# Kernel optimization log

Hardware: AMD Instinct MI355X
Metric: run time of the kernel (lower is better)

Reference implementation:

```python
import jax
import jax.numpy as jnp
from jax import lax
import numpy as np

D_MODEL = 2048
BATCH = 32
SEQ = 256
DEPTH = 2
DEC_BATCH = 8
DEC_SEQ = 4096
PAST_LEN = 512

GRID_W = 64
HEAD_DIM = 64
A_HEADS = 12
A_KV_HEADS = 4
A_GROUP = A_HEADS // A_KV_HEADS
A_WIDTH = A_HEADS * HEAD_DIM
A_KV_WIDTH = A_KV_HEADS * HEAD_DIM
A_WINDOW = 128
A_BLOCK = 128
B_WIDTH = 512
HYENA_ORDER = 2
HYENA_BANDS = 16
HYENA_EMB = 1 + 2 * HYENA_BANDS
HYENA_HIDDEN = 64
SHORT_CONV = 3
C_HEADS = 12
C_WIDTH = C_HEADS * HEAD_DIM
NA_ROWS = 8
NA_COLS = 16
Q_BLOCK = 128
ROPE_BASE = 10000.0
EPS = 1e-6
NEG_INF = -1e30
N_BRANCH = 3
IN_SPLITS = (A_WIDTH, A_KV_WIDTH, A_KV_WIDTH, A_WIDTH, 3 * B_WIDTH, B_WIDTH, 3 * C_WIDTH, C_WIDTH, N_BRANCH * D_MODEL)
IN_WIDTH = sum(IN_SPLITS)
IN_OFFSETS = tuple(int(o) for o in np.cumsum(IN_SPLITS)[:-1])


F32 = jnp.float32


def rms_norm(x, w):
    xf = x.astype(F32)
    y = xf * lax.rsqrt(jnp.mean(xf * xf, axis=-1, keepdims=True) + EPS)
    return (y * w.astype(F32)).astype(x.dtype)


def axial_rope(L):
    t = jnp.arange(L)
    row = (t // GRID_W).astype(F32)
    col = (t % GRID_W).astype(F32)
    nf = HEAD_DIM // 4
    inv = jnp.power(ROPE_BASE, -jnp.arange(nf, dtype=F32) / nf)
    ang = jnp.concatenate([row[:, None] * inv[None], col[:, None] * inv[None]], axis=-1)
    return jnp.cos(ang), jnp.sin(ang)


def apply_rope(x, cos, sin):
    xf = x.astype(F32)
    half = HEAD_DIM // 2
    x1, x2 = xf[..., :half], xf[..., half:]
    c = cos[None, :, None, :]
    s = sin[None, :, None, :]
    return jnp.concatenate([x1 * c - x2 * s, x1 * s + x2 * c], axis=-1).astype(x.dtype)


def project(x, cond, p):
    mod = jnp.matmul(jax.nn.silu(cond), p["w_ada"]) + p["b_ada"]
    shift, scale, gate = jnp.split(mod, 3, axis=-1)
    h = rms_norm(x, p["norm_w"]) * (1 + scale) + shift
    u = jnp.matmul(h, p["w_in"])
    return jnp.split(u, list(IN_OFFSETS), axis=-1), gate


def context_attn(q, k, v, sink):
    Bn, S, Hk, G, dh = q.shape
    nb = S // Q_BLOCK
    scale = dh ** -0.5
    qb = jnp.moveaxis(q.reshape(Bn, nb, Q_BLOCK, Hk, G, dh), 1, 0)

    def block(qi):
        s = jnp.einsum('bqkgd,bskd->bkgqs', qi, k, preferred_element_type=F32) * scale
        if sink is not None:
            sk = jnp.broadcast_to(sink.astype(F32)[None, :, :, None, None], s.shape[:-1] + (1,))
            pr = jax.nn.softmax(jnp.concatenate([s, sk], axis=-1), axis=-1)[..., :S]
        else:
            pr = jax.nn.softmax(s, axis=-1)
        return jnp.einsum('bkgqs,bskd->bqkgd', pr.astype(v.dtype), v)

    o = lax.map(block, qb)
    return jnp.moveaxis(o, 0, 1).reshape(Bn, S, Hk * G * dh)


def window_attn_latent(q, k, v, ctx_k, ctx_v, sink):
    Bn, L, Hk, G, dh = q.shape
    P = ctx_k.shape[1]
    nb = L // A_BLOCK
    span = A_BLOCK + 2 * A_WINDOW
    scale = dh ** -0.5
    pad = ((0, 0), (A_WINDOW, A_WINDOW), (0, 0), (0, 0))
    kp = jnp.pad(k, pad)
    vp = jnp.pad(v, pad)
    qb = jnp.moveaxis(q.reshape(Bn, nb, A_BLOCK, Hk, G, dh), 1, 0)
    sink32 = sink.astype(F32)[None, :, :, None, None]

    def block(args):
        i, qi = args
        start = i * A_BLOCK
        kb = lax.dynamic_slice_in_dim(kp, start, span, axis=1)
        vb = lax.dynamic_slice_in_dim(vp, start, span, axis=1)
        qpos = start + jnp.arange(A_BLOCK)
        kpos = start - A_WINDOW + jnp.arange(span)
        valid = (jnp.abs(qpos[:, None] - kpos[None, :]) <= A_WINDOW) & (kpos >= 0)[None, :] & (kpos < L)[None, :]
        s_loc = jnp.einsum('bqkgd,bskd->bkgqs', qi, kb, preferred_element_type=F32) * scale
        s_loc = jnp.where(valid, s_loc, NEG_INF)
        s_ctx = jnp.einsum('bqkgd,bpkd->bkgqp', qi, ctx_k, preferred_element_type=F32) * scale
        sk = jnp.broadcast_to(sink32, s_loc.shape[:-1] + (1,))
        pr = jax.nn.softmax(jnp.concatenate([s_loc, s_ctx, sk], axis=-1), axis=-1).astype(v.dtype)
        return (jnp.einsum('bkgqs,bskd->bqkgd', pr[..., :span], vb)
                + jnp.einsum('bkgqp,bpkd->bqkgd', pr[..., span:span + P], ctx_v))

    o = lax.map(block, (jnp.arange(nb), qb))
    return jnp.moveaxis(o, 0, 1).reshape(Bn, L, Hk * G * dh)


def neighborhood_attn_latent(q, k, v, ctx_k, ctx_v, rpb):
    Bn, L, H, dh = q.shape
    rows = L // GRID_W
    kr = min(NA_ROWS, rows)
    n_nb = kr * NA_COLS
    scale = dh ** -0.5
    qg = jnp.moveaxis(q.reshape(Bn, rows, GRID_W, H, dh), 1, 0)
    kg = k.reshape(Bn, rows, GRID_W, H, dh)
    vg = v.reshape(Bn, rows, GRID_W, H, dh)
    col = jnp.arange(GRID_W)
    cstart = jnp.clip(col - NA_COLS // 2, 0, GRID_W - NA_COLS)
    col_idx = cstart[:, None] + jnp.arange(NA_COLS)[None, :]
    dcol = col_idx - col[:, None] + (NA_COLS - 1)
    rpb32 = rpb.astype(F32)

    def row_block(args):
        r, qr = args
        rstart = jnp.clip(r - NA_ROWS // 2, 0, rows - kr)
        kband = lax.dynamic_slice_in_dim(kg, rstart, kr, axis=1)
        vband = lax.dynamic_slice_in_dim(vg, rstart, kr, axis=1)
        kn = kband[:, :, col_idx]
        vn = vband[:, :, col_idx]
        drow = rstart + jnp.arange(kr) - r + (NA_ROWS - 1)
        bias = rpb32[:, drow[None, :, None], dcol[:, None, :]]
        s_nb = jnp.einsum('bwhd,brwjhd->bhwrj', qr, kn, preferred_element_type=F32) * scale + bias[None]
        s_nb = s_nb.reshape(Bn, H, GRID_W, n_nb)
        s_ctx = jnp.einsum('bwhd,bphd->bhwp', qr, ctx_k, preferred_element_type=F32) * scale
        pr = jax.nn.softmax(jnp.concatenate([s_nb, s_ctx], axis=-1), axis=-1).astype(v.dtype)
        p_nb = pr[..., :n_nb].reshape(Bn, H, GRID_W, kr, NA_COLS)
        return (jnp.einsum('bhwrj,brwjhd->bwhd', p_nb, vn)
                + jnp.einsum('bhwp,bphd->bwhd', pr[..., n_nb:], ctx_v))

    o = lax.map(row_block, (jnp.arange(rows), qg))
    return jnp.moveaxis(o, 0, 1).reshape(Bn, L, H * dh)


def hyena_spectrum(L, p):
    t = jnp.arange(L, dtype=F32) / L
    bands = 2.0 * jnp.pi * jnp.arange(1, HYENA_BANDS + 1, dtype=F32)
    ang = t[:, None] * bands[None, :]
    feats = jnp.concatenate([t[:, None], jnp.sin(ang), jnp.cos(ang)], axis=-1)
    freq = p["hy_freq"].astype(F32)
    z = jnp.sin(freq[0] * (feats @ p["hy_w1"].astype(F32) + p["hy_b1"].astype(F32)))
    z = jnp.sin(freq[1] * (z @ p["hy_w2"].astype(F32) + p["hy_b2"].astype(F32)))
    h = (z @ p["hy_w3"].astype(F32)).reshape(L, HYENA_ORDER, 2, B_WIDTH)
    h = h * jnp.exp(-jnp.abs(p["hy_decay"].astype(F32))[None] * t[:, None, None, None])
    fwd, bwd = h[:, :, 0], h[:, :, 1]
    two = jnp.concatenate([fwd, jnp.zeros((1, HYENA_ORDER, B_WIDTH), F32), bwd[:0:-1]], axis=0)
    return jnp.fft.rfft(two, axis=0)


def fft_conv(u, spec, skip):
    L = u.shape[1]
    uf = u.astype(F32)
    y = jnp.fft.irfft(jnp.fft.rfft(uf, n=2 * L, axis=1) * spec[None], n=2 * L, axis=1)[:, :L]
    return (y + uf * skip.astype(F32)).astype(u.dtype)


def short_conv(u, w, b):
    L = u.shape[1]
    half = SHORT_CONV // 2
    up = jnp.pad(u, ((0, 0), (half, SHORT_CONV - 1 - half), (0, 0)))
    y = b
    for j in range(SHORT_CONV):
        y = y + up[:, j:j + L] * w[j]
    return y


def hyena_mix(u, p):
    L = u.shape[1]
    spec = hyena_spectrum(L, p)
    u = short_conv(u, p["hy_conv_w"], p["hy_conv_b"])
    v, x1, x2 = jnp.split(u, 3, axis=-1)
    z = x1 * fft_conv(v, spec[:, 0], p["hy_skip"][0])
    return x2 * fft_conv(z, spec[:, 1], p["hy_skip"][1])


def merge_branches(ya, ag, yb, bg, yc, cg, mg, p):
    ga, gb, gc = jnp.split(mg, N_BRANCH, axis=-1)
    m = (jax.nn.sigmoid(ga) * jnp.matmul(ya * jax.nn.silu(ag), p["w_up_a"])
         + jax.nn.sigmoid(gb) * jnp.matmul(yb * jax.nn.silu(bg), p["w_up_b"])
         + jax.nn.sigmoid(gc) * jnp.matmul(yc * jax.nn.silu(cg), p["w_up_c"]))
    return jnp.matmul(m, p["w_out"])


def context_layer(x, cond, p):
    Bn, S, _ = x.shape
    (aq, ak, av, ag, bu, bg, cqkv, cg, mg), gate = project(x, cond, p)
    aq = aq.reshape(Bn, S, A_KV_HEADS, A_GROUP, HEAD_DIM)
    ak = ak.reshape(Bn, S, A_KV_HEADS, HEAD_DIM)
    av = av.reshape(Bn, S, A_KV_HEADS, HEAD_DIM)
    ya = context_attn(aq, ak, av, p["a_sink"].reshape(A_KV_HEADS, A_GROUP))
    yb = hyena_mix(bu, p)
    cq, ck, cv = jnp.split(cqkv, 3, axis=-1)
    cq = cq.reshape(Bn, S, C_HEADS, 1, HEAD_DIM)
    ck = ck.reshape(Bn, S, C_HEADS, HEAD_DIM)
    cv = cv.reshape(Bn, S, C_HEADS, HEAD_DIM)
    yc = context_attn(cq, ck, cv, None)
    out = merge_branches(ya, ag, yb, bg, yc, cg, mg, p)
    return x + gate * out, ak, av, ck, cv


def latent_layer(x, cond, ctx_ak, ctx_av, ctx_ck, ctx_cv, p):
    Bn, L, _ = x.shape
    (aq, ak, av, ag, bu, bg, cqkv, cg, mg), gate = project(x, cond, p)
    cos, sin = axial_rope(L)
    aq = apply_rope(aq.reshape(Bn, L, A_HEADS, HEAD_DIM), cos, sin).reshape(Bn, L, A_KV_HEADS, A_GROUP, HEAD_DIM)
    ak = apply_rope(ak.reshape(Bn, L, A_KV_HEADS, HEAD_DIM), cos, sin)
    av = av.reshape(Bn, L, A_KV_HEADS, HEAD_DIM)
    ya = window_attn_latent(aq, ak, av, ctx_ak, ctx_av, p["a_sink"].reshape(A_KV_HEADS, A_GROUP))
    yb = hyena_mix(bu, p)
    cq, ck, cv = jnp.split(cqkv, 3, axis=-1)
    cq = cq.reshape(Bn, L, C_HEADS, HEAD_DIM)
    ck = ck.reshape(Bn, L, C_HEADS, HEAD_DIM)
    cv = cv.reshape(Bn, L, C_HEADS, HEAD_DIM)
    yc = neighborhood_attn_latent(cq, ck, cv, ctx_ck, ctx_cv, p["c_rpb"])
    out = merge_branches(ya, ag, yb, bg, yc, cg, mg, p)
    return x + gate * out


def setup_inputs(seed: int = 0) -> dict:
    key = jax.random.key(seed)
    ks = jax.random.split(key, 32)

# ... rest of the reference not shown
```

## Files before the change

kernel.hip:

```cpp
#include <hip/hip_runtime.h>
#include <hip/hip_cooperative_groups.h>
#include <cstdio>
#include <cstdint>
namespace cg = cooperative_groups;

#define LAS __attribute__((address_space(3)))
typedef unsigned short bf16_t;
typedef short bf16x8 __attribute__((ext_vector_type(8)));
typedef float f32x4 __attribute__((ext_vector_type(4)));
typedef unsigned u32x4 __attribute__((ext_vector_type(4)));
typedef unsigned u32x2 __attribute__((ext_vector_type(2)));

constexpr int D = 2048, NCTXTOK = 8192, LLAT = 4096, LCTX = 256, PAST = 512;
constexpr int INW = 13312, U7W = 7168, MGW = 6144;
constexpr int NTHREADS = 512;
constexpr int LDS_BYTES = 131072;
constexpr size_t OUT_AK = 83886080ull, OUT_AV = 88080384ull, OUT_CK = 92274688ull, OUT_CV = 104857600ull;
constexpr size_t OFF_MOD = 4096;
constexpr size_t OFF_ROPE = OFF_MOD + 2ull * 9 * 6144 * 4;
constexpr size_t OFF_Z2 = OFF_ROPE + 8192;
constexpr size_t OFF_WTIN = OFF_Z2 + 2ull * 4352 * 64 * 4;
constexpr size_t OFF_WTUP = OFF_WTIN + 13312ull * 2048 * 2;
constexpr size_t OFF_WTOUT = OFF_WTUP + 2048ull * 2048 * 2;
constexpr size_t OFF_SPECL = OFF_WTOUT + 2048ull * 2048 * 2;
// ... 405 lines not shown
        }
        for (int it = blockIdx.x; it < 64; it += gridDim.x) {
            const int o = it >> 5, c0 = (it & 31) * 16;
            __syncthreads();
            const int q = tid >> 5, ts = tid & 31, c = c0 + q;
            const float df = fabsf(dec[o * 1024 + c]), db = fabsf(dec[o * 1024 + 512 + c]), sk = skp[o * 512 + c];
#pragma unroll 1
            for (int i = 0; i < 8; ++i) { const int t = ts + 32 * i; const float* zr = z2 + (size_t)(4096 + t) * 64;
                float af = 0.f, ab = 0.f;
#pragma unroll 4
                for (int j = 0; j < 64; ++j) { const float z = zr[j]; af += z * w3[j * 2048 + o * 1024 + c]; ab += z * w3[j * 2048 + o * 1024 + 512 + c]; }
                const float tt = (float)t * (1.f / 256.f);
                af *= expf(-df * tt); ab *= expf(-db * tt);
                if (t == 0) { data[PHYS(q * 512)] = make_float2(af + sk, 0.f); data[PHYS(q * 512 + 256)] = make_float2(0.f, 0.f); }
                else { data[PHYS(q * 512 + t)] = make_float2(af, 0.f); data[PHYS(q * 512 + 512 - t)] = make_float2(ab, 0.f); } }
            __syncthreads();
            fft_fwd_hi(data, tw, false, tid);
            fft_mid<false>(data, nullptr, (float2*)(P.ws + OFF_SPECS) + (size_t)(o * 512 + c0) * 512, 1.f / 512.f, 0, tid);
        }
        __syncthreads();
        float* s = (float*)smem;
        for (int it = blockIdx.x; it < 4352; it += gridDim.x) {
            int r = it;
            if (r < 3328) { transpose_item(P.in[I_WIN] + (size_t)layer * 2048 * INW, INW, (bf16_t*)(P.ws + OFF_WTIN), 0, r, s, tid); continue; } r -= 3328;
            if (r < 512) { transpose_item(P.in[I_WOUT] + (size_t)layer * 2048 * 2048, 2048, (bf16_t*)(P.ws + OFF_WTOUT), 0, r, s, tid); continue; } r -= 512;
            if (r < 192) { transpose_item(P.in[I_WUA] + (size_t)layer * 768 * 2048, 2048, (bf16_t*)(P.ws + OFF_WTUP), 0, r, s, tid); continue; } r -= 192;
            if (r < 128) { transpose_item(P.in[I_WUB] + (size_t)layer * 512 * 2048, 2048, (bf16_t*)(P.ws + OFF_WTUP), 768, r, s, tid); continue; } r -= 128;
            transpose_item(P.in[I_WUC] + (size_t)layer * 768 * 2048, 2048, (bf16_t*)(P.ws + OFF_WTUP), 1280, r, s, tid);
        }
    }
    const float* nw = P.in[I_NW] + layer * D;
    for (int it = blockIdx.x; it < ck.ntok / 64; it += gridDim.x) {
#pragma unroll 1
        for (int i = 0; i < 8; ++i) {
            const int r = it * 64 + wave * 8 + i, g = ck.tok0 + r;
            const float* x = (layer == 0) ? (g < NCTXTOK ? P.in[I_XP] + (size_t)g * D : P.in[I_XS] + (size_t)(g - NCTXTOK) * D) : P.out + (size_t)g * D;
            const float* md = (const float*)(P.ws + OFF_MOD) + ((size_t)layer * 9 + cond_of(g)) * 6144;
            f32x4 v[8]; float ss = 0.f;
#pragma unroll
            for (int j = 0; j < 8; ++j) { v[j] = *(const f32x4*)(x + lane * 4 + 256 * j); ss += v[j][0] * v[j][0] + v[j][1] * v[j][1] + v[j][2] * v[j][2] + v[j][3] * v[j][3]; }
            const float rstd = rsqrtf(wave_sum(ss) * (1.f / D) + 1e-6f);
            bf16_t* h = (bf16_t*)(P.ws + OFF_H) + (size_t)r * D;
#pragma unroll
            for (int j = 0; j < 8; ++j) { const int k = lane * 4 + 256 * j; const f32x4 w = *(const f32x4*)(nw + k), sh = *(const f32x4*)(md + k), sc = *(const f32x4*)(md + 2048 + k);
                f32x4 y;
#pragma unroll
                for (int e = 0; e < 4; ++e) y[e] = v[j][e] * rstd * w[e] * (1.f + sc[e]) + sh[e];
                u32x2 o; o.x = cvt_pk_bf16(y[0], y[1]); o.y = cvt_pk_bf16(y[2], y[3]); *(u32x2*)(h + k) = o; }
        }
    }
}

__device__ __forceinline__ void hy_transpose_item(const Params& P, float* s, const int layer, const Chunk ck, int item, int tid) {
    const int tb = item >> 5, cb = item & 31, t0 = tb * 64;
    const int ctxrows = ck.nctxb * 256;
    const int Ls = (t0 < ctxrows) ? 256 : 4096; const int tin = (t0 < ctxrows) ? (t0 & 255) : ((t0 - ck.lat_row0) & 4095);
    const bool first = (tin == 0), lastb = (tin + 64 == Ls);
    const bf16_t* U = (const bf16_t*)(P.ws + OFF_U7);
    for (int idx = tid; idx < 66 * 8; idx += NTHREADS) { const int rr = idx >> 3, ch = idx & 7;
        const bool valid = !((rr == 0 && first) || (rr == 65 && lastb));
        u32x4 w = (u32x4){0u, 0u, 0u, 0u};
        if (valid) w = *(const u32x4*)(U + (size_t)(t0 - 1 + rr) * U7W + 2048 + cb * 64 + ch * 8);
        float* d = s + rr * 65 + ch * 8; d[0] = bf_lo(w.x); d[1] = bf_hi(w.x); d[2] = bf_lo(w.y); d[3] = bf_hi(w.y); d[4] = bf_lo(w.z); d[5] = bf_hi(w.z); d[6] = bf_lo(w.w); d[7] = bf_hi(w.w); }
    __syncthreads();
    const int col = tid >> 3, tch = tid & 7, cc = cb * 64 + col;
    float o[8];
    if (cb < 24) { const float* cw = P.in[I_HCW] + (size_t)layer * 3 * 1536; const float w0 = cw[cc], w1 = cw[1536 + cc], w2 = cw[3072 + cc], bb = P.in[I_HCB][layer * 1536 + cc];
#pragma unroll
        for (int i = 0; i < 8; ++i) { const int t = tch * 8 + i; o[i] = bb + w0 * s[t * 65 + col] + w1 * s[(t + 1) * 65 + col] + w2 * s[(t + 2) * 65 + col]; } }
    else {
#pragma unroll
        for (int i = 0; i < 8; ++i) { const int t = tch * 8 + i; o[i] = s[(t + 1) * 65 + col]; } }
    u32x4 w; w.x = cvt_pk_bf16(o[0], o[1]); w.y = cvt_pk_bf16(o[2], o[3]); w.z = cvt_pk_bf16(o[4], o[5]); w.w = cvt_pk_bf16(o[6], o[7]);
    *(u32x4*)((bf16_t*)(P.ws + OFF_H) + (size_t)cc * ck.ntok + t0 + tch * 8) = w;
    __syncthreads();
}

typedef short s16x4 __attribute__((ext_vector_type(4)));
__device__ __forceinline__ void attn_item(const Params& P, unsigned char* smem, const int layer, const Chunk ck, int kind, int b, int h, int qb) {
    int tid_ = threadIdx.x; asm volatile("" : "+v"(tid_));
    const int tid = tid_, lane = tid & 63, wave = tid >> 6, fr = lane & 15, fq = lane >> 4;
    bf16_t* KV = (bf16_t*)smem;
    float* rpbs = (float*)(smem + 4 * 64 * 72 * 2);
    bf16_t* U = (bf16_t*)(P.ws + OFF_U7);
    const bool lat = kind < 2, isA = (kind == 0 || kind == 2);
    const int seq_row0 = lat ? ck.lat_row0 + (b - ck.latb0) * 4096 : b * 256;
    const int q0 = qb * 128;
    const int kh = isA ? h / 3 : h;
    const int qcol = isA ? h * 64 : 4096 + h * 64, kcol = isA ? 768 + kh * 64 : 4864 + h * 64, vcol = isA ? 1024 + kh * 64 : 5632 + h * 64, gcol = isA ? 1280 + h * 64 : 6400 + h * 64;
    int lt0, nlt;
    if (kind == 0) { const int a = q0 - 128 < 0 ? 0 : q0 - 128, e = q0 + 256 > 4096 ? 4096 : q0 + 256; lt0 = a; nlt = (e - a) >> 6; }
    else if (kind == 1) { const int r0 = q0 >> 6; int rs0 = r0 - 4; rs0 = rs0 < 0 ? 0 : (rs0 > 56 ? 56 : rs0); int rs1 = r0 - 3; rs1 = rs1 < 0 ? 0 : (rs1 > 56 ? 56 : rs1); lt0 = rs0 * 64; nlt = rs1 + 8 - rs0; }
    else { lt0 = 0; nlt = 4; }
    const int nct = lat ? 8 : 0, ntiles = nct + nlt;
    const float* cK = isA ? P.in[I_CAK] : P.in[I_CCK]; const float* cV = isA ? P.in[I_CAV] : P.in[I_CCV]; const int HK = isA ? 4 : 12;
    const float2* rope = (const float2*)(P.ws + OFF_ROPE);
    const int qrow = q0 + wave * 16 + fr;
    const int skey = tid >> 3, spc = tid & 7;
    u32x4 raw[4];
#define ATT_ISSUE(ti_) do { if ((ti_) < nct) { \
            const size_t off_ = ((((size_t)b * 2 + layer) * PAST + (size_t)(ti_) * 64 + skey) * HK + kh) * 64 + spc * 8; \
            raw[0] = *(const u32x4*)(cK + off_); raw[1] = *(const u32x4*)(cK + off_ + 4); raw[2] = *(const u32x4*)(cV + off_); raw[3] = *(const u32x4*)(cV + off_ + 4); \
        } else { const int tok_ = lt0 + ((ti_) - nct) * 64 + skey; const bf16_t* rowp_ = U + (size_t)(seq_row0 + tok_) * U7W; \
            raw[0] = *(const u32x4*)(rowp_ + kcol + spc * 8); raw[1] = *(const u32x4*)(rowp_ + vcol + spc * 8); \
            if (kind == 0) raw[2] = *(const u32x4*)(rowp_ + kcol + (spc ^ 4) * 8); } } while (0)
    __syncthreads();
    ATT_ISSUE(0);
    if (kind == 1) { for (int i = tid; i < 465; i += NTHREADS) rpbs[i] = P.in[I_RPB][((size_t)layer * 12 + h) * 465 + i]; }
    bf16x8 qf[2];
    {
        const bf16_t* qp = U + (size_t)(seq_row0 + qrow) * U7W + qcol + fq * 8;
        u32x4 a0 = *(const u32x4*)qp, a1 = *(const u32x4*)(qp + 32);
        if (kind == 0) {
            const int rr = qrow >> 6, cc = qrow & 63;
            float x1[8], x2[8];
#pragma unroll
            for (int e = 0; e < 4; ++e) { x1[2 * e] = bf_lo(a0[e]); x1[2 * e + 1] = bf_hi(a0[e]); x2[2 * e] = bf_lo(a1[e]); x2[2 * e + 1] = bf_hi(a1[e]); }
#pragma unroll
            for (int j = 0; j < 8; ++j) { const int i = fq * 8 + j; const float2 cs = (i < 16) ? rope[rr * 16 + i] : rope[cc * 16 + i - 16];
                const float o1 = x1[j] * cs.x - x2[j] * cs.y, o2 = x1[j] * cs.y + x2[j] * cs.x; x1[j] = o1; x2[j] = o2; }
#pragma unroll
            for (int e = 0; e < 4; ++e) { a0[e] = cvt_pk_bf16(x1[2 * e], x1[2 * e + 1]); a1[e] = cvt_pk_bf16(x2[2 * e], x2[2 * e + 1]); }
        }
        qf[0] = __builtin_bit_cast(bf16x8, a0); qf[1] = __builtin_bit_cast(bf16x8, a1);
    }
    float mrun, lsum;
    if (isA) { mrun = P.in[I_SINK][layer * 12 + h]; lsum = (fq == 0) ? 1.f : 0.f; } else { mrun = -1e30f; lsum = 0.f; }
    f32x4 o[4];
#pragma unroll
    for (int dt = 0; dt < 4; ++dt) o[dt] = (f32x4){0.f, 0.f, 0.f, 0.f};
    for (int ti = 0; ti < ntiles; ++ti) {
        bf16_t* Ks = KV + (ti & 1) * (2 * 64 * 72); bf16_t* Vs = Ks + 64 * 72;
        {
            u32x4 kw, vw;
            if (ti < nct) {
                const f32x4 k0 = __builtin_bit_cast(f32x4, raw[0]), k1 = __builtin_bit_cast(f32x4, raw[1]), v0 = __builtin_bit_cast(f32x4, raw[2]), v1 = __builtin_bit_cast(f32x4, raw[3]);
                kw.x = cvt_pk_bf16(k0[0], k0[1]); kw.y = cvt_pk_bf16(k0[2], k0[3]); kw.z = cvt_pk_bf16(k1[0], k1[1]); kw.w = cvt_pk_bf16(k1[2], k1[3]);
                vw.x = cvt_pk_bf16(v0[0], v0[1]); vw.y = cvt_pk_bf16(v0[2], v0[3]); vw.z = cvt_pk_bf16(v1[0], v1[1]); vw.w = cvt_pk_bf16(v1[2], v1[3]);
            } else {
                kw = raw[0]; vw = raw[1];
                if (kind == 0) {
                    const u32x4 pw = raw[2];
                    const int tok = lt0 + (ti - nct) * 64 + skey;
                    const int rr = tok >> 6, cc = tok & 63; const bool lo = spc < 4;
#pragma unroll
                    for (int e = 0; e < 4; ++e) {
                        float r2[2];
#pragma unroll
                        for (int hh = 0; hh < 2; ++hh) { const int i = (spc & 3) * 8 + 2 * e + hh; const float2 cs = (i < 16) ? rope[rr * 16 + i] : rope[cc * 16 + i - 16];
                            const float mine = hh ? bf_hi(kw[e]) : bf_lo(kw[e]), oth = hh ? bf_hi(pw[e]) : bf_lo(pw[e]);
                            r2[hh] = lo ? (mine * cs.x - oth * cs.y) : (oth * cs.y + mine * cs.x); }
                        kw[e] = cvt_pk_bf16(r2[0], r2[1]); }
                }
            }
            *(u32x4*)(Ks + skey * 72 + spc * 8) = kw;
            *(u32x4*)(Vs + skey * 72 + spc * 8) = vw;
        }
        __syncthreads();
        if (ti + 1 < ntiles) ATT_ISSUE(ti + 1);
        f32x4 sc[4];
#pragma unroll
        for (int st = 0; st < 4; ++st) { sc[st] = (f32x4){0.f, 0.f, 0.f, 0.f};
#pragma unroll
            for (int ks = 0; ks < 2; ++ks) { const bf16x8 a = *(const bf16x8*)(Ks + (st * 16 + fr) * 72 + ks * 32 + fq * 8); sc[st] = __builtin_amdgcn_mfma_f32_16x16x32_bf16(a, qf[ks], sc[st], 0, 0, 0); } }
        float mx = mrun;
        const bool local = ti >= nct; const int ttok0 = lt0 + (ti - nct) * 64;
#pragma unroll
        for (int st = 0; st < 4; ++st)
#pragma unroll
            for (int i = 0; i < 4; ++i) { float sv = sc[st][i] * 0.125f; const int kk = st * 16 + fq * 4 + i;
                if (local && kind == 0) { const int d = qrow - (ttok0 + kk); if (d > 128 || d < -128) sv = -1e30f; }
                if (local && kind == 1) { const int kr = ttok0 >> 6, r = qrow >> 6, w = qrow & 63; int rs = r - 4; rs = rs < 0 ? 0 : (rs > 56 ? 56 : rs); int cs = w - 8; cs = cs < 0 ? 0 : (cs > 48 ? 48 : cs);
                    const bool ok = (kr >= rs) && (kr < rs + 8) && (kk >= cs) && (kk < cs + 16);
                    const int bi = ok ? (kr - r + 7) * 31 + (kk - w + 15) : 0; const float bias = rpbs[bi]; sv = ok ? sv + bias : -1e30f; }
                sc[st][i] = sv; mx = fmaxf(mx, sv); }
        mx = fmaxf(mx, __shfl_xor(mx, 16)); mx = fmaxf(mx, __shfl_xor(mx, 32));
        const float alpha = __expf(mrun - mx); mrun = mx; lsum *= alpha;
#pragma unroll
        for (int dt = 0; dt < 4; ++dt) o[dt] *= alpha;
#pragma unroll
        for (int st = 0; st < 4; ++st)
#pragma unroll
            for (int i = 0; i < 4; ++i) { const float p = __expf(sc[st][i] - mx); lsum += p; sc[st][i] = p; }
#pragma unroll
        for (int k2 = 0; k2 < 2; ++k2) {
            u32x4 pw; pw.x = cvt_pk_bf16(sc[2 * k2][0], sc[2 * k2][1]); pw.y = cvt_pk_bf16(sc[2 * k2][2], sc[2 * k2][3]); pw.z = cvt_pk_bf16(sc[2 * k2 + 1][0], sc[2 * k2 + 1][1]); pw.w = cvt_pk_bf16(sc[2 * k2 + 1][2], sc[2 * k2 + 1][3]);
            const bf16x8 pb = __builtin_bit_cast(bf16x8, pw);
#pragma unroll
            for (int dt = 0; dt < 4; ++dt) { const bf16_t* vp = Vs + (32 * k2 + fq * 4 + (fr >> 2)) * 72 + dt * 16 + 4 * (fr & 3);
                const s16x4 v0 = __builtin_amdgcn_ds_read_tr16_b64_v4i16((LAS s16x4*)vp), v1 = __builtin_amdgcn_ds_read_tr16_b64_v4i16((LAS s16x4*)(vp + 16 * 72));
                bf16x8 aw; aw[0] = v0[0]; aw[1] = v0[1]; aw[2] = v0[2]; aw[3] = v0[3]; aw[4] = v1[0]; aw[5] = v1[1]; aw[6] = v1[2]; aw[7] = v1[3];
                o[dt] = __builtin_amdgcn_mfma_f32_16x16x32_bf16(aw, pb, o[dt], 0, 0, 0); }
        }
    }
#undef ATT_ISSUE
    lsum += __shfl_xor(lsum, 16); lsum += __shfl_xor(lsum, 32);
    const float inv = 1.f / lsum;
    bf16_t* gp = U + (size_t)(seq_row0 + qrow) * U7W + gcol + fq * 4;
#pragma unroll
    for (int dt = 0; dt < 4; ++dt) { const u32x2 gw = *(const u32x2*)(gp + dt * 16);
        const float g0 = bf_lo(gw.x), g1 = bf_hi(gw.x), g2 = bf_lo(gw.y), g3 = bf_hi(gw.y);
        u32x2 ow; ow.x = cvt_pk_bf16(o[dt][0] * inv * g0 * sigmoidf_(g0), o[dt][1] * inv * g1 * sigmoidf_(g1)); ow.y = cvt_pk_bf16(o[dt][2] * inv * g2 * sigmoidf_(g2), o[dt][3] * inv * g3 * sigmoidf_(g3));
        *(u32x2*)(gp + dt * 16) = ow; }
}

__device__ __forceinline__ void phase3a(const Params& P, unsigned char* smem, const int layer, const Chunk ck) {
    int tid_ = threadIdx.x; asm volatile("" : "+v"(tid_));
    const int tid = tid_;
    const int n_latA = ck.nlatb * 12 * 32, n_ctxA = ck.nctxb * 12 * 2;
    const int n_attn = 2 * n_latA + 2 * n_ctxA;
    const int n_tr = (ck.ntok / 64) * 32;
    for (int it = blockIdx.x; it < n_attn + n_tr; it += gridDim.x) {
        if (it < n_attn) {
            int r = it, kind, b, h, qb;
            if (r < 2 * n_latA) { kind = r / n_latA; r -= kind * n_latA; b = ck.latb0 + r / 384; r %= 384; h = r / 32; qb = r % 32; }
            else { r -= 2 * n_latA; kind = 2 + r / n_ctxA; r %= n_ctxA; b = r / 24; r %= 24; h = r >> 1; qb = r & 1; }
            attn_item(P, smem, layer, ck, kind, b, h, qb);
        } else {
            __syncthreads();
            hy_transpose_item(P, (float*)smem, layer, ck, it - n_attn, tid);
        }
    }
}

__device__ __forceinline__ void phase3b(const Params& P, unsigned char* smem, const int layer, const Chunk ck) {
    int tid_ = threadIdx.x; asm volatile("" : "+v"(tid_));
    const int tid = tid_;
    float2* data = (float2*)smem; float2* tw = (float2*)(smem + FFT_DATA_BYTES);
    fft_init_tw(tw, tid);
    const bf16_t* T = (const bf16_t*)(P.ws + OFF_H);
    bf16_t* U = (bf16_t*)(P.ws + OFF_U7);
    const int npair = ck.nlatb / 2, nlat_items = npair * 512, nctx_items = ck.nctxb ? 512 : 0;
    const size_t nt = (size_t)ck.ntok;
    for (int it = blockIdx.x; it < nlat_items + nctx_items; it += gridDim.x) {
        const bool lat = it < nlat_items;
        const int c = lat ? (it & 511) : ((it - nlat_items) & 511);
        const int pr = lat ? (it >> 9) : 0;
        const bf16_t* tv = T + (size_t)c * nt; const bf16_t* tx1 = T + (size_t)(512 + c) * nt; const bf16_t* tx2 = T + (size_t)(1024 + c) * nt; const bf16_t* tg = T + (size_t)(1536 + c) * nt;
        const float2* sp0 = lat ? (const float2*)(P.ws + OFF_SPECL) + (size_t)c * 8192 : (const float2*)(P.ws + OFF_SPECS) + (size_t)c * 512;
        const float2* sp1 = lat ? sp0 + (size_t)512 * 8192 : sp0 + (size_t)512 * 512;
        const int spmask = lat ? 8191 : 511;
        __syncthreads();
#define HY_MAP(idx, valid, rA, rB) do { if (lat) { valid = (idx) < 4096; rA = ck.lat_row0 + pr * 8192 + (idx); rB = rA + 4096; } \
                                        else { const int q_ = (idx) >> 9, t_ = (idx) & 511; valid = t_ < 256; rA = q_ * 512 + t_; rB = rA + 256; } } while (0)
#pragma unroll
        for (int i = 0; i < 2; ++i) { const int idx = (tid + 512 * i) * 8; bool valid; int rA, rB; HY_MAP(idx, valid, rA, rB);
            float2* dp = data + PHYS(idx);
            if (valid) { const u32x4 a = *(const u32x4*)(tv + rA), bq = *(const u32x4*)(tv + rB);
#pragma unroll
                for (int e = 0; e < 4; ++e) { dp[2 * e] = make_float2(bf_lo(a[e]), bf_lo(bq[e])); dp[2 * e + 1] = make_float2(bf_hi(a[e]), bf_hi(bq[e])); } }
            else {
#pragma unroll
                for (int e = 0; e < 8; ++e) dp[e] = make_float2(0.f, 0.f); } }
        __syncthreads();
        fft_fwd_hi(data, tw, lat, tid);
        fft_mid<true>(data, sp0, nullptr, 1.f, spmask, tid);
        fft_inv_hi(data, tw, lat, tid);
#pragma unroll
        for (int i = 0; i < 2; ++i) { const int idx = (tid + 512 * i) * 8; bool valid; int rA, rB; HY_MAP(idx, valid, rA, rB);
            float2* dp = data + PHYS(idx);
            if (valid) { const u32x4 a = *(const u32x4*)(tx1 + rA), bq = *(const u32x4*)(tx1 + rB);
#pragma unroll
                for (int e = 0; e < 4; ++e) { float2 v0 = dp[2 * e], v1 = dp[2 * e + 1]; dp[2 * e] = make_float2(v0.x * bf_lo(a[e]), v0.y * bf_lo(bq[e])); dp[2 * e + 1] = make_float2(v1.x * bf_hi(a[e]), v1.y * bf_hi(bq[e])); } }
            else {
#pragma unroll
                for (int e = 0; e < 8; ++e) dp[e] = make_float2(0.f, 0.f); } }
        __syncthreads();
        fft_fwd_hi(data, tw, lat, tid);
        fft_mid<true>(data, sp1, nullptr, 1.f, spmask, tid);
        fft_inv_hi(data, tw, lat, tid);
// ... 79 lines not shown
```

Measured before the change: 10.24 ms.

## Share KV tiles across GQA heads and query blocks in attention items

Each attention work item now handles all three query heads sharing one KV head in mixer A, and two 128-row query blocks in mixer C. Each staged K/V tile is therefore reused by several softmax states, which cuts redundant global loads, bf16 conversion and rotary work on keys. Masking is specialised per tile type via templates, and softmax switches to exp2 with the scale pre-folded. The Hyena transpose item is widened from 64 to 256 channels per block. The cost is more registers per thread (multiple accumulator states) and fewer work items for load balancing.

```diff
diff --git a/kernel.hip b/kernel.hip
--- a/kernel.hip
+++ b/kernel.hip
@@ -481,50 +481,111 @@
 }
 
 __device__ __forceinline__ void hy_transpose_item(const Params& P, float* s, const int layer, const Chunk ck, int item, int tid) {
-    const int tb = item >> 5, cb = item & 31, t0 = tb * 64;
+    const int tb = item >> 3, cb = item & 7, t0 = tb * 64;
     const int ctxrows = ck.nctxb * 256;
     const int Ls = (t0 < ctxrows) ? 256 : 4096; const int tin = (t0 < ctxrows) ? (t0 & 255) : ((t0 - ck.lat_row0) & 4095);
     const bool first = (tin == 0), lastb = (tin + 64 == Ls);
     const bf16_t* U = (const bf16_t*)(P.ws + OFF_U7);
-    for (int idx = tid; idx < 66 * 8; idx += NTHREADS) { const int rr = idx >> 3, ch = idx & 7;
+    for (int idx = tid; idx < 66 * 32; idx += NTHREADS) { const int rr = idx >> 5, ch = idx & 31;
         const bool valid = !((rr == 0 && first) || (rr == 65 && lastb));
         u32x4 w = (u32x4){0u, 0u, 0u, 0u};
-        if (valid) w = *(const u32x4*)(U + (size_t)(t0 - 1 + rr) * U7W + 2048 + cb * 64 + ch * 8);
-        float* d = s + rr * 65 + ch * 8; d[0] = bf_lo(w.x); d[1] = bf_hi(w.x); d[2] = bf_lo(w.y); d[3] = bf_hi(w.y); d[4] = bf_lo(w.z); d[5] = bf_hi(w.z); d[6] = bf_lo(w.w); d[7] = bf_hi(w.w); }
+        if (valid) w = *(const u32x4*)(U + (size_t)(t0 - 1 + rr) * U7W + 2048 + cb * 256 + ch * 8);
+        float* d = s + rr * 257 + ch * 8; d[0] = bf_lo(w.x); d[1] = bf_hi(w.x); d[2] = bf_lo(w.y); d[3] = bf_hi(w.y); d[4] = bf_lo(w.z); d[5] = bf_hi(w.z); d[6] = bf_lo(w.w); d[7] = bf_hi(w.w); }
     __syncthreads();
-    const int col = tid >> 3, tch = tid & 7, cc = cb * 64 + col;
-    float o[8];
-    if (cb < 24) { const float* cw = P.in[I_HCW] + (size_t)layer * 3 * 1536; const float w0 = cw[cc], w1 = cw[1536 + cc], w2 = cw[3072 + cc], bb = P.in[I_HCB][layer * 1536 + cc];
-#pragma unroll
-        for (int i = 0; i < 8; ++i) { const int t = tch * 8 + i; o[i] = bb + w0 * s[t * 65 + col] + w1 * s[(t + 1) * 65 + col] + w2 * s[(t + 2) * 65 + col]; } }
-    else {
-#pragma unroll
-        for (int i = 0; i < 8; ++i) { const int t = tch * 8 + i; o[i] = s[(t + 1) * 65 + col]; } }
-    u32x4 w; w.x = cvt_pk_bf16(o[0], o[1]); w.y = cvt_pk_bf16(o[2], o[3]); w.z = cvt_pk_bf16(o[4], o[5]); w.w = cvt_pk_bf16(o[6], o[7]);
-    *(u32x4*)((bf16_t*)(P.ws + OFF_H) + (size_t)cc * ck.ntok + t0 + tch * 8) = w;
+    const int tch = tid & 7;
+#pragma unroll
+    for (int j = 0; j < 4; ++j) {
+        const int col = (tid >> 3) + 64 * j, cc = cb * 256 + col;
+        float o[8];
+        if (cb < 6) { const float* cw = P.in[I_HCW] + (size_t)layer * 3 * 1536; const float w0 = cw[cc], w1 = cw[1536 + cc], w2 = cw[3072 + cc], bb = P.in[I_HCB][layer * 1536 + cc];
+#pragma unroll
+            for (int i = 0; i < 8; ++i) { const int t = tch * 8 + i; o[i] = bb + w0 * s[t * 257 + col] + w1 * s[(t + 1) * 257 + col] + w2 * s[(t + 2) * 257 + col]; } }
+        else {
+#pragma unroll
+            for (int i = 0; i < 8; ++i) { const int t = tch * 8 + i; o[i] = s[(t + 1) * 257 + col]; } }
+        u32x4 w; w.x = cvt_pk_bf16(o[0], o[1]); w.y = cvt_pk_bf16(o[2], o[3]); w.z = cvt_pk_bf16(o[4], o[5]); w.w = cvt_pk_bf16(o[6], o[7]);
+        *(u32x4*)((bf16_t*)(P.ws + OFF_H) + (size_t)cc * ck.ntok + t0 + tch * 8) = w;
+    }
     __syncthreads();
 }
 
 typedef short s16x4 __attribute__((ext_vector_type(4)));
-__device__ __forceinline__ void attn_item(const Params& P, unsigned char* smem, const int layer, const Chunk ck, int kind, int b, int h, int qb) {
+struct AttnSt { float mrun, lsum; f32x4 o[4]; };
+template <int MASK>
+__device__ __forceinline__ void attn_tile(AttnSt& st_, const bf16_t* Ks, const bf16_t* Vs, const bf16x8 (&qf)[2], const float* rpbs, int qrow, int ttok0, int fr, int fq) {
+    const float C1 = 0.125f * 1.4426950408889634f, LOG2E = 1.4426950408889634f;
+    f32x4 sc[4];
+#pragma unroll
+    for (int st = 0; st < 4; ++st) { sc[st] = (f32x4){0.f, 0.f, 0.f, 0.f};
+#pragma unroll
+        for (int ks = 0; ks < 2; ++ks) { const bf16x8 a = *(const bf16x8*)(Ks + (st * 16 + fr) * 72 + ks * 32 + fq * 8); sc[st] = __builtin_amdgcn_mfma_f32_16x16x32_bf16(a, qf[ks], sc[st], 0, 0, 0); } }
+    float mx = st_.mrun;
+    if (MASK == 0) {
+#pragma unroll
+        for (int st = 0; st < 4; ++st)
+#pragma unroll
+            for (int i = 0; i < 4; ++i) { const float sv = sc[st][i] * C1; sc[st][i] = sv; mx = __builtin_fmaxf(mx, sv); }
+    } else if (MASK == 1) {
+        const int dl = qrow - ttok0 - fq * 4 + 128;
+#pragma unroll
+        for (int st = 0; st < 4; ++st)
+#pragma unroll
+            for (int i = 0; i < 4; ++i) { const bool ok = (unsigned)(dl - (st * 16 + i)) <= 256u; const float sv = ok ? sc[st][i] * C1 : -1e30f; sc[st][i] = sv; mx = __builtin_fmaxf(mx, sv); }
+    } else {
+        const int kr = ttok0 >> 6, r = qrow >> 6, w = qrow & 63; int rs = r - 4; rs = rs < 0 ? 0 : (rs > 56 ? 56 : rs); int cs = w - 8; cs = cs < 0 ? 0 : (cs > 48 ? 48 : cs);
+        const bool rowok = (kr >= rs) && (kr < rs + 8);
+        const int kk0 = fq * 4, brow = (kr - r + 7) * 31 - w + 15 + kk0, cl = kk0 - cs;
+        float bias[16];
+#pragma unroll
+        for (int st = 0; st < 4; ++st)
+#pragma unroll
+            for (int i = 0; i < 4; ++i) { const bool ok = rowok && ((unsigned)(cl + st * 16 + i) < 16u); bias[st * 4 + i] = rpbs[ok ? brow + st * 16 + i : 0]; }
+#pragma unroll
+        for (int st = 0; st < 4; ++st)
+#pragma unroll
+            for (int i = 0; i < 4; ++i) { const bool ok = rowok && ((unsigned)(cl + st * 16 + i) < 16u); const float sv = ok ? sc[st][i] * C1 + bias[st * 4 + i] * LOG2E : -1e30f; sc[st][i] = sv; mx = __builtin_fmaxf(mx, sv); }
+    }
+    mx = __builtin_fmaxf(mx, __shfl_xor(mx, 16)); mx = __builtin_fmaxf(mx, __shfl_xor(mx, 32));
+    const float alpha = __builtin_amdgcn_exp2f(st_.mrun - mx); st_.mrun = mx; float ls = st_.lsum * alpha;
+#pragma unroll
+    for (int dt = 0; dt < 4; ++dt) st_.o[dt] *= alpha;
+#pragma unroll
+    for (int st = 0; st < 4; ++st)
+#pragma unroll
+        for (int i = 0; i < 4; ++i) { const float p = __builtin_amdgcn_exp2f(sc[st][i] - mx); ls += p; sc[st][i] = p; }
+    st_.lsum = ls;
+#pragma unroll
+    for (int k2 = 0; k2 < 2; ++k2) {
+        u32x4 pw; pw.x = cvt_pk_bf16(sc[2 * k2][0], sc[2 * k2][1]); pw.y = cvt_pk_bf16(sc[2 * k2][2], sc[2 * k2][3]); pw.z = cvt_pk_bf16(sc[2 * k2 + 1][0], sc[2 * k2 + 1][1]); pw.w = cvt_pk_bf16(sc[2 * k2 + 1][2], sc[2 * k2 + 1][3]);
+        const bf16x8 pb = __builtin_bit_cast(bf16x8, pw);
+#pragma unroll
+        for (int dt = 0; dt < 4; ++dt) { const bf16_t* vp = Vs + (32 * k2 + fq * 4 + (fr >> 2)) * 72 + dt * 16 + 4 * (fr & 3);
+            const s16x4 v0 = __builtin_amdgcn_ds_read_tr16_b64_v4i16((LAS s16x4*)vp), v1 = __builtin_amdgcn_ds_read_tr16_b64_v4i16((LAS s16x4*)(vp + 16 * 72));
+            bf16x8 aw; aw[0] = v0[0]; aw[1] = v0[1]; aw[2] = v0[2]; aw[3] = v0[3]; aw[4] = v1[0]; aw[5] = v1[1]; aw[6] = v1[2]; aw[7] = v1[3];
+            st_.o[dt] = __builtin_amdgcn_mfma_f32_16x16x32_bf16(aw, pb, st_.o[dt], 0, 0, 0); }
+    }
+}
+template <int NG>
+__device__ __forceinline__ void attn_item(const Params& P, unsigned char* smem, const int layer, const Chunk ck, int kind, int b, int hh_, int qb) {
     int tid_ = threadIdx.x; asm volatile("" : "+v"(tid_));
     const int tid = tid_, lane = tid & 63, wave = tid >> 6, fr = lane & 15, fq = lane >> 4;
     bf16_t* KV = (bf16_t*)smem;
     float* rpbs = (float*)(smem + 4 * 64 * 72 * 2);
     bf16_t* U = (bf16_t*)(P.ws + OFF_U7);
-    const bool lat = kind < 2, isA = (kind == 0 || kind == 2);
+    const bool lat = kind < 2, isA = (NG == 3);
     const int seq_row0 = lat ? ck.lat_row0 + (b - ck.latb0) * 4096 : b * 256;
-    const int q0 = qb * 128;
-    const int kh = isA ? h / 3 : h;
-    const int qcol = isA ? h * 64 : 4096 + h * 64, kcol = isA ? 768 + kh * 64 : 4864 + h * 64, vcol = isA ? 1024 + kh * 64 : 5632 + h * 64, gcol = isA ? 1280 + h * 64 : 6400 + h * 64;
+    const int QR = isA ? 128 : 256;
+    const int q0 = qb * QR;
+    const int kh = hh_;
+    const int kcol = isA ? 768 + kh * 64 : 4864 + kh * 64, vcol = isA ? 1024 + kh * 64 : 5632 + kh * 64;
     int lt0, nlt;
     if (kind == 0) { const int a = q0 - 128 < 0 ? 0 : q0 - 128, e = q0 + 256 > 4096 ? 4096 : q0 + 256; lt0 = a; nlt = (e - a) >> 6; }
-    else if (kind == 1) { const int r0 = q0 >> 6; int rs0 = r0 - 4; rs0 = rs0 < 0 ? 0 : (rs0 > 56 ? 56 : rs0); int rs1 = r0 - 3; rs1 = rs1 < 0 ? 0 : (rs1 > 56 ? 56 : rs1); lt0 = rs0 * 64; nlt = rs1 + 8 - rs0; }
+    else if (kind == 1) { const int r0 = q0 >> 6; int rs0 = r0 - 4; rs0 = rs0 < 0 ? 0 : (rs0 > 56 ? 56 : rs0); int rs1 = r0 - 1; rs1 = rs1 < 0 ? 0 : (rs1 > 56 ? 56 : rs1); lt0 = rs0 * 64; nlt = rs1 + 8 - rs0; }
     else { lt0 = 0; nlt = 4; }
     const int nct = lat ? 8 : 0, ntiles = nct + nlt;
+    const int nplain = lat ? nct : ntiles;
     const float* cK = isA ? P.in[I_CAK] : P.in[I_CCK]; const float* cV = isA ? P.in[I_CAV] : P.in[I_CCV]; const int HK = isA ? 4 : 12;
     const float2* rope = (const float2*)(P.ws + OFF_ROPE);
-    const int qrow = q0 + wave * 16 + fr;
     const int skey = tid >> 3, spc = tid & 7;
     u32x4 raw[4];
 #define ATT_ISSUE(ti_) do { if ((ti_) < nct) { \
@@ -533,15 +594,34 @@
         } else { const int tok_ = lt0 + ((ti_) - nct) * 64 + skey; const bf16_t* rowp_ = U + (size_t)(seq_row0 + tok_) * U7W; \
             raw[0] = *(const u32x4*)(rowp_ + kcol + spc * 8); raw[1] = *(const u32x4*)(rowp_ + vcol + spc * 8); \
             if (kind == 0) raw[2] = *(const u32x4*)(rowp_ + kcol + (spc ^ 4) * 8); } } while (0)
+#define ATT_COMMIT(ti_) do { bf16_t* Ks_ = KV + ((ti_) & 1) * (2 * 64 * 72); bf16_t* Vs_ = Ks_ + 64 * 72; u32x4 kw, vw; \
+        if ((ti_) < nct) { \
+            const f32x4 k0 = __builtin_bit_cast(f32x4, raw[0]), k1 = __builtin_bit_cast(f32x4, raw[1]), v0 = __builtin_bit_cast(f32x4, raw[2]), v1 = __builtin_bit_cast(f32x4, raw[3]); \
+            kw.x = cvt_pk_bf16(k0[0], k0[1]); kw.y = cvt_pk_bf16(k0[2], k0[3]); kw.z = cvt_pk_bf16(k1[0], k1[1]); kw.w = cvt_pk_bf16(k1[2], k1[3]); \
+            vw.x = cvt_pk_bf16(v0[0], v0[1]); vw.y = cvt_pk_bf16(v0[2], v0[3]); vw.z = cvt_pk_bf16(v1[0], v1[1]); vw.w = cvt_pk_bf16(v1[2], v1[3]); \
+        } else { kw = raw[0]; vw = raw[1]; \
+            if (kind == 0) { const u32x4 pw = raw[2]; const int tok = lt0 + ((ti_) - nct) * 64 + skey; const int rr = tok >> 6, cc = tok & 63; const bool lo = spc < 4; \
+                _Pragma("unroll") for (int e = 0; e < 4; ++e) { float r2[2]; \
+                    _Pragma("unroll") for (int hh = 0; hh < 2; ++hh) { const int i = (spc & 3) * 8 + 2 * e + hh; const float2 cs = (i < 16) ? rope[rr * 16 + i] : rope[cc * 16 + i - 16]; \
+                        const float mine = hh ? bf_hi(kw[e]) : bf_lo(kw[e]), oth = hh ? bf_hi(pw[e]) : bf_lo(pw[e]); \
+                        r2[hh] = lo ? (mine * cs.x - oth * cs.y) : (oth * cs.y + mine * cs.x); } \
+                    kw[e] = cvt_pk_bf16(r2[0], r2[1]); } } } \
+        *(u32x4*)(Ks_ + skey * 72 + spc * 8) = kw; *(u32x4*)(Vs_ + skey * 72 + spc * 8) = vw; } while (0)
     __syncthreads();
     ATT_ISSUE(0);
-    if (kind == 1) { for (int i = tid; i < 465; i += NTHREADS) rpbs[i] = P.in[I_RPB][((size_t)layer * 12 + h) * 465 + i]; }
-    bf16x8 qf[2];
-    {
-        const bf16_t* qp = U + (size_t)(seq_row0 + qrow) * U7W + qcol + fq * 8;
+    if (kind == 1) { for (int i = tid; i < 465; i += NTHREADS) rpbs[i] = P.in[I_RPB][((size_t)layer * 12 + kh) * 465 + i]; }
+    int qrow[NG], hd[NG];
+    bf16x8 qf[NG][2];
+    AttnSt S[NG];
+#pragma unroll
+    for (int g = 0; g < NG; ++g) {
+        qrow[g] = isA ? q0 + wave * 16 + fr : q0 + g * 128 + wave * 16 + fr;
+        hd[g] = isA ? kh * 3 + g : kh;
+        const int qcol = isA ? hd[g] * 64 : 4096 + hd[g] * 64;
+        const bf16_t* qp = U + (size_t)(seq_row0 + qrow[g]) * U7W + qcol + fq * 8;
         u32x4 a0 = *(const u32x4*)qp, a1 = *(const u32x4*)(qp + 32);
         if (kind == 0) {
-            const int rr = qrow >> 6, cc = qrow & 63;
+            const int rr = qrow[g] >> 6, cc = qrow[g] & 63;
             float x1[8], x2[8];
 #pragma unroll
             for (int e = 0; e < 4; ++e) { x1[2 * e] = bf_lo(a0[e]); x1[2 * e + 1] = bf_hi(a0[e]); x2[2 * e] = bf_lo(a1[e]); x2[2 * e + 1] = bf_hi(a1[e]); }
@@ -551,100 +631,69 @@
 #pragma unroll
             for (int e = 0; e < 4; ++e) { a0[e] = cvt_pk_bf16(x1[2 * e], x1[2 * e + 1]); a1[e] = cvt_pk_bf16(x2[2 * e], x2[2 * e + 1]); }
         }
-        qf[0] = __builtin_bit_cast(bf16x8, a0); qf[1] = __builtin_bit_cast(bf16x8, a1);
-    }
-    float mrun, lsum;
-    if (isA) { mrun = P.in[I_SINK][layer * 12 + h]; lsum = (fq == 0) ? 1.f : 0.f; } else { mrun = -1e30f; lsum = 0.f; }
-    f32x4 o[4];
-#pragma unroll
-    for (int dt = 0; dt < 4; ++dt) o[dt] = (f32x4){0.f, 0.f, 0.f, 0.f};
-    for (int ti = 0; ti < ntiles; ++ti) {
-        bf16_t* Ks = KV + (ti & 1) * (2 * 64 * 72); bf16_t* Vs = Ks + 64 * 72;
-        {
-            u32x4 kw, vw;
-            if (ti < nct) {
-                const f32x4 k0 = __builtin_bit_cast(f32x4, raw[0]), k1 = __builtin_bit_cast(f32x4, raw[1]), v0 = __builtin_bit_cast(f32x4, raw[2]), v1 = __builtin_bit_cast(f32x4, raw[3]);
-                kw.x = cvt_pk_bf16(k0[0], k0[1]); kw.y = cvt_pk_bf16(k0[2], k0[3]); kw.z = cvt_pk_bf16(k1[0], k1[1]); kw.w = cvt_pk_bf16(k1[2], k1[3]);
-                vw.x = cvt_pk_bf16(v0[0], v0[1]); vw.y = cvt_pk_bf16(v0[2], v0[3]); vw.z = cvt_pk_bf16(v1[0], v1[1]); vw.w = cvt_pk_bf16(v1[2], v1[3]);
-            } else {
-                kw = raw[0]; vw = raw[1];
-                if (kind == 0) {
-                    const u32x4 pw = raw[2];
-                    const int tok = lt0 + (ti - nct) * 64 + skey;
-                    const int rr = tok >> 6, cc = tok & 63; const bool lo = spc < 4;
-#pragma unroll
-                    for (int e = 0; e < 4; ++e) {
-                        float r2[2];
-#pragma unroll
-                        for (int hh = 0; hh < 2; ++hh) { const int i = (spc & 3) * 8 + 2 * e + hh; const float2 cs = (i < 16) ? rope[rr * 16 + i] : rope[cc * 16 + i - 16];
-                            const float mine = hh ? bf_hi(kw[e]) : bf_lo(kw[e]), oth = hh ? bf_hi(pw[e]) : bf_lo(pw[e]);
-                            r2[hh] = lo ? (mine * cs.x - oth * cs.y) : (oth * cs.y + mine * cs.x); }
-                        kw[e] = cvt_pk_bf16(r2[0], r2[1]); }
-                }
-            }
-            *(u32x4*)(Ks + skey * 72 + spc * 8) = kw;
-            *(u32x4*)(Vs + skey * 72 + spc * 8) = vw;
-        }
+        qf[g][0] = __builtin_bit_cast(bf16x8, a0); qf[g][1] = __builtin_bit_cast(bf16x8, a1);
+        if (isA) { S[g].mrun = P.in[I_SINK][layer * 12 + hd[g]] * 1.4426950408889634f; S[g].lsum = (fq == 0) ? 1.f : 0.f; } else { S[g].mrun = -1e30f; S[g].lsum = 0.f; }
+#pragma unroll
+        for (int dt = 0; dt < 4; ++dt) S[g].o[dt] = (f32x4){0.f, 0.f, 0.f, 0.f};
+    }
+    int ti = 0;
+    for (; ti < nplain; ++ti) {
+        ATT_COMMIT(ti);
         __syncthreads();
         if (ti + 1 < ntiles) ATT_ISSUE(ti + 1);
-        f32x4 sc[4];
-#pragma unroll
-        for (int st = 0; st < 4; ++st) { sc[st] = (f32x4){0.f, 0.f, 0.f, 0.f};
-#pragma unroll
-            for (int ks = 0; ks < 2; ++ks) { const bf16x8 a = *(const bf16x8*)(Ks + (st * 16 + fr) * 72 + ks * 32 + fq * 8); sc[st] = __builtin_amdgcn_mfma_f32_16x16x32_bf16(a, qf[ks], sc[st], 0, 0, 0); } }
-        float mx = mrun;
-        const bool local = ti >= nct; const int ttok0 = lt0 + (ti - nct) * 64;
-#pragma unroll
-        for (int st = 0; st < 4; ++st)
-#pragma unroll
-            for (int i = 0; i < 4; ++i) { float sv = sc[st][i] * 0.125f; const int kk = st * 16 + fq * 4 + i;
-                if (local && kind == 0) { const int d = qrow - (ttok0 + kk); if (d > 128 || d < -128) sv = -1e30f; }
-                if (local && kind == 1) { const int kr = ttok0 >> 6, r = qrow >> 6, w = qrow & 63; int rs = r - 4; rs = rs < 0 ? 0 : (rs > 56 ? 56 : rs); int cs = w - 8; cs = cs < 0 ? 0 : (cs > 48 ? 48 : cs);
-                    const bool ok = (kr >= rs) && (kr < rs + 8) && (kk >= cs) && (kk < cs + 16);
-                    const int bi = ok ? (kr - r + 7) * 31 + (kk - w + 15) : 0; const float bias = rpbs[bi]; sv = ok ? sv + bias : -1e30f; }
-                sc[st][i] = sv; mx = fmaxf(mx, sv); }
-        mx = fmaxf(mx, __shfl_xor(mx, 16)); mx = fmaxf(mx, __shfl_xor(mx, 32));
-        const float alpha = __expf(mrun - mx); mrun = mx; lsum *= alpha;
-#pragma unroll
-        for (int dt = 0; dt < 4; ++dt) o[dt] *= alpha;
-#pragma unroll
-        for (int st = 0; st < 4; ++st)
-#pragma unroll
-            for (int i = 0; i < 4; ++i) { const float p = __expf(sc[st][i] - mx); lsum += p; sc[st][i] = p; }
-#pragma unroll
-        for (int k2 = 0; k2 < 2; ++k2) {
-            u32x4 pw; pw.x = cvt_pk_bf16(sc[2 * k2][0], sc[2 * k2][1]); pw.y = cvt_pk_bf16(sc[2 * k2][2], sc[2 * k2][3]); pw.z = cvt_pk_bf16(sc[2 * k2 + 1][0], sc[2 * k2 + 1][1]); pw.w = cvt_pk_bf16(sc[2 * k2 + 1][2], sc[2 * k2 + 1][3]);
-            const bf16x8 pb = __builtin_bit_cast(bf16x8, pw);
-#pragma unroll
-            for (int dt = 0; dt < 4; ++dt) { const bf16_t* vp = Vs + (32 * k2 + fq * 4 + (fr >> 2)) * 72 + dt * 16 + 4 * (fr & 3);
-                const s16x4 v0 = __builtin_amdgcn_ds_read_tr16_b64_v4i16((LAS s16x4*)vp), v1 = __builtin_amdgcn_ds_read_tr16_b64_v4i16((LAS s16x4*)(vp + 16 * 72));
-                bf16x8 aw; aw[0] = v0[0]; aw[1] = v0[1]; aw[2] = v0[2]; aw[3] = v0[3]; aw[4] = v1[0]; aw[5] = v1[1]; aw[6] = v1[2]; aw[7] = v1[3];
-                o[dt] = __builtin_amdgcn_mfma_f32_16x16x32_bf16(aw, pb, o[dt], 0, 0, 0); }
+        const bf16_t* Ks = KV + (ti & 1) * (2 * 64 * 72);
+#pragma unroll
+        for (int g = 0; g < NG; ++g) attn_tile<0>(S[g], Ks, Ks + 64 * 72, qf[g], rpbs, qrow[g], 0, fr, fq);
+    }
+    if (kind == 0) {
+        for (; ti < ntiles; ++ti) {
+            ATT_COMMIT(ti);
+            __syncthreads();
+            if (ti + 1 < ntiles) ATT_ISSUE(ti + 1);
+            const bf16_t* Ks = KV + (ti & 1) * (2 * 64 * 72);
+#pragma unroll
+            for (int g = 0; g < NG; ++g) attn_tile<1>(S[g], Ks, Ks + 64 * 72, qf[g], rpbs, qrow[g], lt0 + (ti - nct) * 64, fr, fq);
+        }
+    } else {
+        for (; ti < ntiles; ++ti) {
+            ATT_COMMIT(ti);
+            __syncthreads();
+            if (ti + 1 < ntiles) ATT_ISSUE(ti + 1);
+            const bf16_t* Ks = KV + (ti & 1) * (2 * 64 * 72);
+#pragma unroll
+            for (int g = 0; g < NG; ++g) attn_tile<2>(S[g], Ks, Ks + 64 * 72, qf[g], rpbs, qrow[g], lt0 + (ti - nct) * 64, fr, fq);
         }
     }
 #undef ATT_ISSUE
-    lsum += __shfl_xor(lsum, 16); lsum += __shfl_xor(lsum, 32);
-    const float inv = 1.f / lsum;
-    bf16_t* gp = U + (size_t)(seq_row0 + qrow) * U7W + gcol + fq * 4;
-#pragma unroll
-    for (int dt = 0; dt < 4; ++dt) { const u32x2 gw = *(const u32x2*)(gp + dt * 16);
-        const float g0 = bf_lo(gw.x), g1 = bf_hi(gw.x), g2 = bf_lo(gw.y), g3 = bf_hi(gw.y);
-        u32x2 ow; ow.x = cvt_pk_bf16(o[dt][0] * inv * g0 * sigmoidf_(g0), o[dt][1] * inv * g1 * sigmoidf_(g1)); ow.y = cvt_pk_bf16(o[dt][2] * inv * g2 * sigmoidf_(g2), o[dt][3] * inv * g3 * sigmoidf_(g3));
-        *(u32x2*)(gp + dt * 16) = ow; }
+#undef ATT_COMMIT
+#pragma unroll
+    for (int g = 0; g < NG; ++g) {
+        float lsum = S[g].lsum;
+        lsum += __shfl_xor(lsum, 16); lsum += __shfl_xor(lsum, 32);
+        const float inv = 1.f / lsum;
+        const int gcol = isA ? 1280 + hd[g] * 64 : 6400 + hd[g] * 64;
+        bf16_t* gp = U + (size_t)(seq_row0 + qrow[g]) * U7W + gcol + fq * 4;
+#pragma unroll
+        for (int dt = 0; dt < 4; ++dt) { const u32x2 gw = *(const u32x2*)(gp + dt * 16);
+            const float g0 = bf_lo(gw.x), g1 = bf_hi(gw.x), g2 = bf_lo(gw.y), g3 = bf_hi(gw.y);
+            u32x2 ow; ow.x = cvt_pk_bf16(S[g].o[dt][0] * inv * g0 * sigmoidf_(g0), S[g].o[dt][1] * inv * g1 * sigmoidf_(g1)); ow.y = cvt_pk_bf16(S[g].o[dt][2] * inv * g2 * sigmoidf_(g2), S[g].o[dt][3] * inv * g3 * sigmoidf_(g3));
+            *(u32x2*)(gp + dt * 16) = ow; }
+    }
 }
 
 __device__ __forceinline__ void phase3a(const Params& P, unsigned char* smem, const int layer, const Chunk ck) {
     int tid_ = threadIdx.x; asm volatile("" : "+v"(tid_));
     const int tid = tid_;
-    const int n_latA = ck.nlatb * 12 * 32, n_ctxA = ck.nctxb * 12 * 2;
-    const int n_attn = 2 * n_latA + 2 * n_ctxA;
-    const int n_tr = (ck.ntok / 64) * 32;
+    const int n_latC = ck.nlatb * 12 * 16, n_latA = ck.nlatb * 4 * 32, n_ctxC = ck.nctxb * 12, n_ctxA = ck.nctxb * 4 * 2;
+    const int n_attn = n_latC + n_latA + n_ctxC + n_ctxA;
+    const int n_tr = (ck.ntok / 64) * 8;
     for (int it = blockIdx.x; it < n_attn + n_tr; it += gridDim.x) {
         if (it < n_attn) {
-            int r = it, kind, b, h, qb;
-            if (r < 2 * n_latA) { kind = r / n_latA; r -= kind * n_latA; b = ck.latb0 + r / 384; r %= 384; h = r / 32; qb = r % 32; }
-            else { r -= 2 * n_latA; kind = 2 + r / n_ctxA; r %= n_ctxA; b = r / 24; r %= 24; h = r >> 1; qb = r & 1; }
-            attn_item(P, smem, layer, ck, kind, b, h, qb);
+            int r = it;
+            if (r < n_latC) { const int b = ck.latb0 + r / 192; r %= 192; attn_item<2>(P, smem, layer, ck, 1, b, r >> 4, r & 15); }
+            else if ((r -= n_latC) < n_latA) { const int b = ck.latb0 + r / 128; r %= 128; attn_item<3>(P, smem, layer, ck, 0, b, r >> 5, r & 31); }
+            else if ((r -= n_latA) < n_ctxC) { attn_item<2>(P, smem, layer, ck, 3, r / 12, r % 12, 0); }
+            else { r -= n_ctxC; attn_item<3>(P, smem, layer, ck, 2, r >> 3, (r >> 1) & 3, r & 1); }
         } else {
             __syncthreads();
             hy_transpose_item(P, (float*)smem, layer, ck, it - n_attn, tid);
```

New measurement: 9.562 ms. -6.6%, faster.
